# Optimization experiments

Measured on AMD Instinct MI355X. Metric: run time of the kernel, lower is better.

Reference implementation:

```python
import math
import jax
import jax.numpy as jnp
from jax import lax
import numpy as np


D_MODEL = 1024
BATCH = 8
SEQ = 4096
DEPTH = 2

GRID_W = 64
CTX_LEN = 256
EPS = 1e-6
ROPE_BASE = 10000.0

BR_WIDTH = D_MODEL // 2
A_DK = 128
A_DV = 128
A_HEADS = BR_WIDTH // A_DK
A_WIDTH = A_HEADS * A_DV
A_CONV = 5
A_CHUNK = 64
B_HD = 64
B_Q_HEADS = BR_WIDTH // B_HD
B_KV_HEADS = B_Q_HEADS // 4
B_WIDTH = B_Q_HEADS * B_HD
WINDOW = 128
B_BLOCK = 128
C_HD = 128
C_HEADS = BR_WIDTH // C_HD
C_WIDTH = C_HEADS * C_HD
C_CHUNK = 64
N_BRANCH = 3

SPLIT_SIZES = (3 * A_WIDTH, A_WIDTH, 2 * A_HEADS, 2 * A_HEADS,
               B_Q_HEADS * B_HD, 2 * B_KV_HEADS * B_HD, B_WIDTH,
               3 * C_WIDTH, C_WIDTH, N_BRANCH * D_MODEL)
SPLIT_POINTS = tuple(int(v) for v in np.cumsum(SPLIT_SIZES)[:-1])
IN_WIDTH = int(sum(SPLIT_SIZES))


def rms_norm(x, w):
    xf = x.astype(jnp.float32)
    y = xf * lax.rsqrt(jnp.mean(xf * xf, axis=-1, keepdims=True) + EPS)
    return (y * w.astype(jnp.float32)).astype(x.dtype)


def l2_normalize(x):
    xf = x.astype(jnp.float32)
    return xf * lax.rsqrt(jnp.sum(xf * xf, axis=-1, keepdims=True) + EPS)


def to_heads(x, h):
    b, t, _ = x.shape
    return x.reshape(b, t, h, -1).transpose(0, 2, 1, 3)


def from_heads(x):
    b, h, t, d = x.shape
    return x.transpose(0, 2, 1, 3).reshape(b, t, h * d)


def flip_t(a):
    return jnp.flip(a, axis=2)


def rope_angles(pos, n_freq):
    inv = ROPE_BASE ** (-jnp.arange(n_freq, dtype=jnp.float32) / n_freq)
    return pos[:, None] * inv[None, :]


def apply_rot(x, ang):
    x1, x2 = jnp.split(x, 2, axis=-1)
    cos = jnp.cos(ang).astype(x.dtype)
    sin = jnp.sin(ang).astype(x.dtype)
    return jnp.concatenate([x1 * cos - x2 * sin, x1 * sin + x2 * cos], axis=-1)


def apply_axial(x, ang_r, ang_c):
    half = x.shape[-1] // 2
    return jnp.concatenate([apply_rot(x[..., :half], ang_r), apply_rot(x[..., half:], ang_c)], axis=-1)


def short_conv(x, w):
    k = w.shape[0]
    p = k // 2
    return lax.conv_general_dilated(x, w[:, None, :].astype(x.dtype), window_strides=(1,),
                                    padding=[(p, p)], dimension_numbers=('NWC', 'WIO', 'NWC'),
                                    feature_group_count=x.shape[-1])


def gated_delta_chunk(q, k, v, g, beta, s0):
    b, h, t, dk = q.shape
    dv = v.shape[-1]
    c = A_CHUNK
    n = t // c
    q = q.reshape(b, h, n, c, dk)
    k = k.reshape(b, h, n, c, dk)
    v = v.reshape(b, h, n, c, dv)
    g = jnp.cumsum(g.reshape(b, h, n, c), axis=-1)
    beta = beta.reshape(b, h, n, c)
    incl = jnp.tril(jnp.ones((c, c), dtype=bool))
    strict = jnp.tril(jnp.ones((c, c), dtype=bool), -1)
    decay = jnp.exp(jnp.where(incl, g[..., :, None] - g[..., None, :], -jnp.inf))
    kb = k * beta[..., None]
    lmat = jnp.where(strict, jnp.einsum('bhnid,bhnjd->bhnij', kb, k) * decay, 0.0)
    eye = jnp.eye(c, dtype=jnp.float32)
    tinv = lax.linalg.triangular_solve(lmat + eye, jnp.broadcast_to(eye, lmat.shape),
                                       left_side=True, lower=True)
    u = jnp.einsum('bhnij,bhnjd->bhnid', tinv, v * beta[..., None])
    w = jnp.einsum('bhnij,bhnjd->bhnid', tinv, kb * jnp.exp(g)[..., None])
    qk = jnp.einsum('bhnid,bhnjd->bhnij', q, k) * decay
    q_dec = q * jnp.exp(g)[..., None]
    g_last = g[..., -1]
    k_tail = k * jnp.exp(g_last[..., None] - g)[..., None]

    def step(state, inp):
        u_n, w_n, qk_n, qd_n, kt_n, gl_n = inp
        v_new = u_n - jnp.einsum('bhcd,bhde->bhce', w_n, state)
        o_n = jnp.einsum('bhcd,bhde->bhce', qd_n, state) + jnp.einsum('bhij,bhje->bhie', qk_n, v_new)
        state = state * jnp.exp(gl_n)[..., None, None] + jnp.einsum('bhcd,bhce->bhde', kt_n, v_new)
        return state, o_n

    mv = lambda a: jnp.moveaxis(a, 2, 0)
    s_fin, o = lax.scan(step, s0, (mv(u), mv(w), mv(qk), mv(q_dec), mv(k_tail), mv(g_last)))
    return jnp.moveaxis(o, 0, 2).reshape(b, h, t, dv), s_fin


def delta_prep(qkv, b_raw, a_raw, conv_w, a_log, dt_bias):
    qkv = jax.nn.silu(short_conv(qkv, conv_w))
    q, k, v = jnp.split(qkv, 3, axis=-1)
    q = l2_normalize(to_heads(q, A_HEADS)) * (A_DK ** -0.5)
    k = l2_normalize(to_heads(k, A_HEADS))
    v = to_heads(v, A_HEADS).astype(jnp.float32)
    beta = jax.nn.sigmoid(b_raw.astype(jnp.float32)).transpose(0, 2, 1)
    g = -jnp.exp(a_log.astype(jnp.float32))[None, :, None] * jax.nn.softplus(
        (a_raw.astype(jnp.float32) + dt_bias.astype(jnp.float32)).transpose(0, 2, 1))
    return q, k, v, beta, g


def bidir_delta(q, k, v, beta, g, s0_f, s0_b):
    h = A_HEADS
    o_f, s_f = gated_delta_chunk(q, k, v, g[:, :h], beta[:, :h], s0_f)
    o_b, s_b = gated_delta_chunk(flip_t(q), flip_t(k), flip_t(v), flip_t(g[:, h:]), flip_t(beta[:, h:]), s0_b)
    return o_f + flip_t(o_b), s_f, s_b


def gated_head_rmsnorm(o, z, w):
    o = o * lax.rsqrt(jnp.mean(o * o, axis=-1, keepdims=True) + EPS) * w.astype(jnp.float32)
    return (from_heads(o) * jax.nn.silu(z.astype(jnp.float32))).astype(z.dtype)


def window_attention(q, k, v, k_ctx, v_ctx, sink):
    b, t, hq, dh = q.shape
    hkv = k.shape[2]
    grp = hq // hkv
    blk = B_BLOCK
    nb = t // blk
    l = k_ctx.shape[1]
    scale = dh ** -0.5
    qb = q.reshape(b, nb, blk, hkv, grp, dh)
    pad = ((0, 0), (blk, blk), (0, 0), (0, 0))
    kp = jnp.pad(k, pad).reshape(b, nb + 2, blk, hkv, dh)
    vp = jnp.pad(v, pad).reshape(b, nb + 2, blk, hkv, dh)
    kw = jnp.concatenate([kp[:, :-2], kp[:, 1:-1], kp[:, 2:]], axis=2)
    vw = jnp.concatenate([vp[:, :-2], vp[:, 1:-1], vp[:, 2:]], axis=2)
    s_win = jnp.einsum('bnqhgd,bnkhd->bnhgqk', qb, kw).astype(jnp.float32) * scale
    s_ctx = jnp.einsum('bnqhgd,blhd->bnhgql', qb, k_ctx).astype(jnp.float32) * scale
    rel = jnp.arange(3 * blk)[None, :] - blk - jnp.arange(blk)[:, None]
    kpos = jnp.arange(nb)[:, None] * blk - blk + jnp.arange(3 * blk)[None, :]
    valid = (jnp.abs(rel) <= WINDOW)[None] & ((kpos >= 0) & (kpos < t))[:, None, :]
    s_win = jnp.where(valid[None, :, None, None], s_win, -jnp.inf)
    sink_s = jnp.broadcast_to(sink.astype(jnp.float32).reshape(1, 1, hkv, grp, 1, 1), s_win.shape[:-1] + (1,))
    p = jax.nn.softmax(jnp.concatenate([sink_s, s_ctx, s_win], axis=-1), axis=-1)
    p_ctx = p[..., 1:1 + l].astype(v.dtype)
    p_win = p[..., 1 + l:].astype(v.dtype)
    o = (jnp.einsum('bnhgql,blhd->bnqhgd', p_ctx, v_ctx)
         + jnp.einsum('bnhgqk,bnkhd->bnqhgd', p_win, vw))
    return o.reshape(b, t, hq * dh)


def context_attention(q, k, v, sink):
    b, l, hq, dh = q.shape
    hkv = k.shape[2]
    grp = hq // hkv
    qg = q.reshape(b, l, hkv, grp, dh)
    s = jnp.einsum('bqhgd,bkhd->bhgqk', qg, k).astype(jnp.float32) * (dh ** -0.5)
    sink_s = jnp.broadcast_to(sink.astype(jnp.float32).reshape(1, hkv, grp, 1, 1), s.shape[:-1] + (1,))
    p = jax.nn.softmax(jnp.concatenate([sink_s, s], axis=-1), axis=-1)[..., 1:]
    o = jnp.einsum('bhgqk,bkhd->bqhgd', p.astype(v.dtype), v)
    return o.reshape(b, l, hq * dh)


def retention_chunk(q, k, v, log_gamma, s0):
    b, h, t, dk = q.shape
    dv = v.shape[-1]
    c = C_CHUNK
    n = t // c
    q = q.reshape(b, h, n, c, dk)
    k = k.reshape(b, h, n, c, dk)
    v = v.reshape(b, h, n, c, dv)
    idx = jnp.arange(c, dtype=jnp.float32)
    lg = log_gamma.astype(jnp.float32)[:, None]
    incl = jnp.tril(jnp.ones((c, c), dtype=bool))
    dmask = jnp.exp(jnp.where(incl, (idx[:, None] - idx[None, :]) * lg[:, :, None], -jnp.inf))
    o_inner = jnp.einsum('bhnij,bhnje->bhnie',
                         jnp.einsum('bhnid,bhnjd->bhnij', q, k) * dmask[None, :, None], v)
    q_dec = q * jnp.exp((idx + 1.0) * lg)[None, :, None, :, None]
    k_dec = k * jnp.exp((c - 1.0 - idx) * lg)[None, :, None, :, None]
    chunk_dec = jnp.exp(c * lg)[None, :, :, None]

    def step(state, inp):
        qd_n, kd_n, v_n = inp
        o_n = jnp.einsum('bhcd,bhde->bhce', qd_n, state)
        state = state * chunk_dec + jnp.einsum('bhcd,bhce->bhde', kd_n, v_n)
        return state, o_n

    mv = lambda a: jnp.moveaxis(a, 2, 0)
    s_fin, o_cross = lax.scan(step, s0, (mv(q_dec), mv(k_dec), mv(v)))
    o = o_inner + jnp.moveaxis(o_cross, 0, 2)
    return o.reshape(b, h, t, dv), s_fin


def retention_prep(qkv, ang):
    q, k, v = jnp.split(qkv, 3, axis=-1)
    q = to_heads(q, C_HEADS).astype(jnp.float32)
    k = to_heads(k, C_HEADS).astype(jnp.float32) * (C_HD ** -0.5)
    v = to_heads(v, C_HEADS).astype(jnp.float32)
    if ang is not None:
        q = apply_rot(q, ang)
        k = apply_rot(k, ang)
    return q, k, v


def bidir_retention(q, k, v, log_gamma, s0_f, s0_b):
    h = C_HEADS
    o_f, s_f = retention_chunk(q, k, v, log_gamma[:h], s0_f)
    o_b, s_b = retention_chunk(flip_t(q), flip_t(k), flip_t(v), log_gamma[h:], s0_b)
    return o_f + flip_t(o_b), s_f, s_b


def retention_out(o, z, w):
    mu = jnp.mean(o, axis=-1, keepdims=True)
    var = jnp.mean(jnp.square(o - mu), axis=-1, keepdims=True)
    o = from_heads((o - mu) * lax.rsqrt(var + EPS)) * w.astype(jnp.float32)
    return (o * jax.nn.silu(z.astype(jnp.float32))).astype(z.dtype)


def merge_branches(y_a, y_b, y_c, logits, w_br, w_o):
    g_a, g_b, g_c = jnp.split(jax.nn.sigmoid(logits), 3, axis=-1)
    merged = g_a * (y_a @ w_br[0]) + g_b * (y_b @ w_br[1]) + g_c * (y_c @ w_br[2])
    return merged @ w_o

# ... rest of the reference not shown
```

## Files before the change

### kernel.hip

```cpp
#ifndef CPU_EMU
#include <hip/hip_runtime.h>
#include <hip/hip_cooperative_groups.h>
#include <cstdio>
#include <cstdint>
namespace cg = cooperative_groups;
#define DEVI __device__ __forceinline__
#define HD __host__ __device__ __forceinline__
#define CFENCE() asm volatile("" ::: "memory")
#define LAUNDER(x) asm volatile("" : "+v"(x))
#define SCHEDB() __builtin_amdgcn_sched_barrier(0)
#else
#define CFENCE() do {} while (0)
#define LAUNDER(x) do {} while (0)
#define SCHEDB() do {} while (0)
#include <cstring>
#include <cmath>
#include <cstdio>
#include <cstdint>
#include <cstddef>
#define DEVI inline
#define HD inline
#endif

#ifndef CPU_EMU
// ... 137 lines not shown
    v.G = (float*)(ws + WS_G); v.BETA = (float*)(ws + WS_BETA); v.CTX1 = (float*)(ws + WS_CTX1);
    v.XN = (bf16_t*)(ws + WS_XN); v.AQKV = (bf16_t*)(ws + WS_AQKV); v.CQKV = (bf16_t*)(ws + WS_CQKV); v.BQ = (bf16_t*)(ws + WS_BQ); v.BKV = (bf16_t*)(ws + WS_BKV);
    v.PA = (bf16_t*)(ws + WS_PA); v.PC = (bf16_t*)(ws + WS_PC); v.Y = v.AQKV; v.Z = v.CQKV; v.L = v.CQKV; v.MRG = v.XN; v.T = (bf16_t*)(ws + WS_T); v.HALO = (bf16_t*)(ws + WS_HALO);
    v.PAb[0] = (bf16_t*)outbuf; v.PCb[0] = (bf16_t*)outbuf + (size_t)MT * 512; v.PAb[1] = (bf16_t*)(ws + WS_PB1); v.PCb[1] = (bf16_t*)(ws + WS_PB1) + (size_t)ML * 512;
    return v;
}

HD int map_g1(int n) { return n < 1536 ? n : (n < 2048 ? 2064 + (n - 1536) : (n < 2304 ? 2576 + (n - 2048) : 3344 + (n - 2304))); }
HD int map_z(int n) { return n < 512 ? 1536 + n : (n < 1024 ? 2832 + (n - 512) : 4880 + (n - 1024)); }

DEVI float wave_sum(float v, int lane) {
#pragma unroll
    for (int o = 32; o >= 1; o >>= 1) v += shfl_f(v, lane ^ o);
    return v;
}
template <int W> DEVI float grp_sum(float v, int lane) {
#pragma unroll
    for (int o = W / 2; o >= 1; o >>= 1) v += shfl_f(v, lane ^ o);
    return v;
}
DEVI f32x4 ldg4(const float* p) { f32x4 v; __builtin_memcpy(&v, p, 16); return v; }
DEVI void stg4(float* p, const f32x4& v) { __builtin_memcpy(p, &v, 16); }

DEVI void prep_tile(const Ctx& cx, LQ unsigned char* lds, const float* src, int ld, int srccol0, int k0, bf16_t* dst, int K, int n0) {
    const int wave = RFL(cx.tid >> 6), lane = cx.tid & 63;
    LQ float* tl = (LQ float*)(lds + wave * 16640);
    { const int r = lane >> 4, c4 = (lane & 15) * 4; f32x4 w[16];
#pragma unroll
      for (int i = 0; i < 16; ++i) w[i] = ldg4(src + (size_t)(k0 + r + 4 * i) * ld + srccol0 + c4);
#pragma unroll
      for (int i = 0; i < 16; ++i)
#pragma unroll
          for (int e = 0; e < 4; ++e) tl[(r + 4 * i) * 65 + c4 + e] = w[i][e]; }
    WSYNC();
    { const int kc = (lane & 7) * 8;
#pragma unroll
      for (int i = 0; i < 8; ++i) { const int n = (lane >> 3) + 8 * i; float a[8];
#pragma unroll
          for (int e = 0; e < 8; ++e) a[e] = tl[(kc + e) * 65 + n];
          *(U4*)(dst + (size_t)(n0 + n) * K + k0 + kc) = pack8(a); } }
    WSYNC();
}
DEVI void phase_prep_w(const Ctx& cx, const Params& p, LQ unsigned char* lds, int l) {
    const Views v = make_views(p.ws);
    constexpr int T1 = (N1 / 64) * 16, TZ = (NZ / 64) * 16, TM = (NMG / 64) * 16, TB = 3 * 16 * 8, TO = 16 * 16, TL = T1 + TZ + TM + TB + TO;
    for (int t = RFL(cx.tid >> 6) * cx.nblk + cx.bid; t < TL; t += 8 * cx.nblk) {
        int r = t;
        const float* win = p.w_in + (size_t)l * DM * INW;
        if (r < T1) { const int nt = r / 16, kt = r % 16; prep_tile(cx, lds, win, INW, map_g1(nt * 64), kt * 64, v.W1, DM, nt * 64); continue; } r -= T1;
        if (r < TZ) { const int nt = r / 16, kt = r % 16; prep_tile(cx, lds, win, INW, map_z(nt * 64), kt * 64, v.WZ, DM, nt * 64); continue; } r -= TZ;
        if (r < TM) { const int nt = r / 16, kt = r % 16; prep_tile(cx, lds, win, INW, 5392 + nt * 64, kt * 64, v.WM, DM, nt * 64); continue; } r -= TM;
        if (r < TB) { const int br = r / 128, r2 = r % 128, nt = r2 / 8, kt = r2 % 8; prep_tile(cx, lds, p.w_branch + ((size_t)l * 3 + br) * 512 * DM, DM, nt * 64, kt * 64, v.WB + (size_t)br * DM * 512, 512, nt * 64); continue; } r -= TB;
        { const int nt = r / 16, kt = r % 16; prep_tile(cx, lds, p.w_out + (size_t)l * DM * DM, DM, nt * 64, kt * 64, v.WO, DM, nt * 64); }
    }
}
DEVI void phase_prep(const Ctx& cx, const Params& p, LQ unsigned char* lds) {
    const Views v = make_views(p.ws); const TI ti = thread_info(cx);
    phase_prep_w(cx, p, lds, 0);
    long tb = ti.id; LAUNDER(tb);
    for (long i = tb; i < (long)NLAYER * 16 * DM; i += ti.n) { const int l = (int)(i / (16 * DM)), j = (int)((i / DM) % 16), k = (int)(i % DM); v.WAB[i] = p.w_in[((size_t)l * DM + k) * INW + 2048 + j]; }
    LAUNDER(tb);
    for (long i = tb; i < 64 * 16; i += ti.n) { const int pos = (int)(i >> 4), f = (int)(i & 15); const float ang = (float)pos * powf(10000.0f, -(float)f / 16.0f); v.TAX[i] = cosf(ang); v.TAX[1024 + i] = sinf(ang); }
    LAUNDER(tb);
    for (long i = tb; i < (long)SEQ * 64; i += ti.n) { const int pos = (int)(i >> 6), f = (int)(i & 63); const float ang = (float)pos * powf(10000.0f, -(float)f / 64.0f); v.TRET[i] = cosf(ang); v.TRET[(size_t)SEQ * 64 + i] = sinf(ang); }
    {
        const int wave = RFL(cx.tid >> 6), lane = cx.tid & 63, nl = lane & 7, ks = lane >> 3;
        for (int it = wave * cx.nblk + cx.bid; it < NLAYER * (NB + 1) * 384; it += 8 * cx.nblk) {
            const int l = it / ((NB + 1) * 384), rem = it % ((NB + 1) * 384), b = rem / 384, n = (rem % 384) * 8 + nl;
            const float* cv = (b < NB ? p.c + (size_t)b * DM : p.c_ctx) + ks * 128;
            const float* w = p.w_ada + (size_t)l * DM * 3072 + (size_t)ks * 128 * 3072 + n;
            float acc = 0.f;
#pragma unroll 8
            for (int k = 0; k < 128; ++k) { const float cvk = cv[k]; acc += (cvk / (1.0f + FEXP(-cvk))) * w[(size_t)k * 3072]; }
            acc += shfl_f(acc, lane ^ 8); acc += shfl_f(acc, lane ^ 16); acc += shfl_f(acc, lane ^ 32);
            if (ks == 0) v.MOD[((size_t)l * (NB + 1) + b) * 3072 + n] = acc + p.b_ada[l * 3072 + n];
        }
    }
}

DEVI const float* xrow_in(const Params& p, const Views& v, int layer, int m) {
    if (layer == 0) return m < ML ? p.x + (size_t)m * DM : p.ctx + (size_t)(m - ML) * DM;
    return m < ML ? p.out + (size_t)m * DM : v.CTX1 + (size_t)(m - ML) * DM;
}
DEVI void phase_norm(const Ctx& cx, const Params& p, int layer) {
    const Views v = make_views(p.ws);
    const int wave = RFL(cx.tid >> 6), lane = cx.tid & 63;
    const float* nw = p.norm_w + layer * DM; const float* wab = v.WAB + (size_t)layer * 16 * DM;
    for (int qd = wave * cx.nblk + cx.bid; qd < MT / 4; qd += 8 * cx.nblk) {
        f32x4 xv[4][4];
#pragma unroll
        for (int r = 0; r < 4; ++r) { const int m = 4 * qd + r; const float* xr = xrow_in(p, v, layer, m); float ss = 0.f;
#pragma unroll
            for (int j = 0; j < 4; ++j) { xv[r][j] = ldg4(xr + 256 * j + 4 * lane); ss += xv[r][j][0] * xv[r][j][0] + xv[r][j][1] * xv[r][j][1] + xv[r][j][2] * xv[r][j][2] + xv[r][j][3] * xv[r][j][3]; }
            ss = wave_sum(ss, lane);
            const float rr = 1.0f / sqrtf(ss * (1.0f / DM) + EPSF);
            const int b = m < ML ? m / SEQ : NB; const float* mod = v.MOD + ((size_t)layer * (NB + 1) + b) * 3072;
#pragma unroll
            for (int j = 0; j < 4; ++j) { const int k0 = 256 * j + 4 * lane; const f32x4 n4 = ldg4(nw + k0), s4 = ldg4(mod + 1024 + k0), h4 = ldg4(mod + k0);
#pragma unroll
                for (int e = 0; e < 4; ++e) xv[r][j][e] = xv[r][j][e] * rr * n4[e] * (1.0f + s4[e]) + h4[e];
                unsigned long long w = (unsigned long long)pk2(xv[r][j][0], xv[r][j][1]) | ((unsigned long long)pk2(xv[r][j][2], xv[r][j][3]) << 32);
                *(unsigned long long*)(v.XN + (size_t)m * DM + k0) = w; } }
        float mine[4] = {0.f, 0.f, 0.f, 0.f};
#pragma unroll 2
        for (int jj = 0; jj < 16; ++jj) { float a[4] = {0.f, 0.f, 0.f, 0.f};
#pragma unroll
            for (int j = 0; j < 4; ++j) { const f32x4 w4 = ldg4(wab + jj * DM + 256 * j + 4 * lane);
#pragma unroll
                for (int r = 0; r < 4; ++r) a[r] += xv[r][j][0] * w4[0] + xv[r][j][1] * w4[1] + xv[r][j][2] * w4[2] + xv[r][j][3] * w4[3]; }
#pragma unroll
            for (int r = 0; r < 4; ++r) { a[r] = wave_sum(a[r], lane); if (lane == jj) mine[r] = a[r]; } }
#pragma unroll
        for (int r = 0; r < 4; ++r) { const size_t m = (size_t)4 * qd + r;
            if (lane < 8) v.BETA[m * 8 + lane] = sigmoidf_(mine[r]);
            else if (lane < 16) v.G[m * 8 + lane - 8] = -expf(p.a_log[layer * 8 + lane - 8]) * softplusf_(mine[r] + p.a_dt_bias[layer * 8 + lane - 8]); }
    }
}

template <int PRB = 0> DEVI void phase_conv(const Ctx& cx, const Params& p, int layer) {
    const Views v = make_views(p.ws); const TI ti = thread_info(cx);
    const float* cw = p.a_conv_w + (size_t)layer * 5 * 1536;
    for (long it = ti.id; it < (long)(MT / 64) * 768; it += ti.n) {
        const int gch = (int)(it / 768), c = 2 * (int)(it % 768);
        const bool lat = gch < ML / 64; const int ci = lat ? gch % NCH_L : (gch - ML / 64) % NCH_C; const bool first = ci == 0, last = ci == (lat ? NCH_L : NCH_C) - 1;
        bf16_t* col = v.AQKV + (size_t)gch * 64 * 1536 + c;
        float wa[5], wb[5];
#pragma unroll
        for (int j = 0; j < 5; ++j) { wa[j] = cw[j * 1536 + c]; wb[j] = cw[j * 1536 + c + 1]; }
        unsigned xw[68];
        xw[0] = first ? 0u : *(const unsigned*)(v.HALO + ((size_t)(gch - 1) * 4 + 2) * 1536 + c); xw[1] = first ? 0u : *(const unsigned*)(v.HALO + ((size_t)(gch - 1) * 4 + 3) * 1536 + c);
        xw[66] = last ? 0u : *(const unsigned*)(v.HALO + ((size_t)(gch + 1) * 4 + 0) * 1536 + c); xw[67] = last ? 0u : *(const unsigned*)(v.HALO + ((size_t)(gch + 1) * 4 + 1) * 1536 + c);
#pragma unroll
        for (int t = 0; t < 64; ++t) xw[2 + t] = *(const unsigned*)(col + (size_t)t * 1536);
#pragma unroll
        for (int t = 0; t < 64; ++t) {
            float ya = 0.f, yb = 0.f;
#pragma unroll
            for (int j = 0; j < 5; ++j) { ya += wa[j] * lo16(xw[t + j]); yb += wb[j] * hi16(xw[t + j]); }
            *(unsigned*)(col + (size_t)t * 1536) = pk2(ya / (1.0f + FEXP(-ya)), yb / (1.0f + FEXP(-yb))); }
    }
}

DEVI void phase_prep2(const Ctx& cx, const Params& p, int layer) {
    const Views v = make_views(p.ws);
    const int wave = RFL(cx.tid >> 6), lane = cx.tid & 63;
    for (int m = wave * cx.nblk + cx.bid; m < MT; m += 8 * cx.nblk) {
        {
            bf16_t* ptr = v.AQKV + (size_t)m * 1536 + 16 * lane; float f[16]; unpack8(*(const U4*)ptr, f); unpack8(*(const U4*)(ptr + 8), f + 8);
            float ss = 0.f;
#pragma unroll
            for (int e = 0; e < 16; ++e) ss += f[e] * f[e];
            ss = grp_sum<8>(ss, lane);
            const float sc = (1.0f / sqrtf(ss + EPSF)) * (lane < 32 ? 0.08838834764831845f : 1.0f);
#pragma unroll
            for (int e = 0; e < 16; ++e) f[e] *= sc;
            *(U4*)ptr = pack8(f); *(U4*)(ptr + 8) = pack8(f + 8);
        }
        if (m < ML && lane < 40) {
            const int t = m % SEQ, hh = lane >> 2, pu = lane & 3, half = pu >> 1, ch = pu & 1; const int pos = half == 0 ? t / GRIDW : t % GRIDW;
            bf16_t* ptr = (hh < 8 ? v.BQ + (size_t)m * 512 + hh * 64 : v.BKV + (size_t)m * 256 + (hh - 8) * 64) + half * 32 + ch * 8;
            float x1[8], x2[8]; unpack8(*(const U4*)ptr, x1); unpack8(*(const U4*)(ptr + 16), x2);
            const float* cs = v.TAX + pos * 16 + ch * 8; const float* sn = cs + 1024;
#pragma unroll
            for (int e = 0; e < 8; ++e) { const float a = x1[e], bb = x2[e]; x1[e] = a * cs[e] - bb * sn[e]; x2[e] = a * sn[e] + bb * cs[e]; }
            *(U4*)ptr = pack8(x1); *(U4*)(ptr + 16) = pack8(x2);
        }
        {
            const int which = lane >> 5, h = (lane >> 3) & 3, pu = lane & 7;
            bf16_t* ptr = v.CQKV + (size_t)m * 1536 + which * 512 + h * 128 + pu * 8;
            const float sc = which == 1 ? 0.08838834764831845f : 1.0f;
            if (m < ML) {
                float x1[8], x2[8]; unpack8(*(const U4*)ptr, x1); unpack8(*(const U4*)(ptr + 64), x2);
                const float* cs = v.TRET + (size_t)(m % SEQ) * 64 + pu * 8; const float* sn = cs + (size_t)SEQ * 64;
#pragma unroll
                for (int e = 0; e < 8; ++e) { const float a = x1[e] * sc, bb = x2[e] * sc; x1[e] = a * cs[e] - bb * sn[e]; x2[e] = a * sn[e] + bb * cs[e]; }
                *(U4*)ptr = pack8(x1); *(U4*)(ptr + 64) = pack8(x2);
            } else if (which == 1) {
                float x1[8], x2[8]; unpack8(*(const U4*)ptr, x1); unpack8(*(const U4*)(ptr + 64), x2);
#pragma unroll
                for (int e = 0; e < 8; ++e) { x1[e] *= sc; x2[e] *= sc; }
                *(U4*)ptr = pack8(x1); *(U4*)(ptr + 64) = pack8(x2);
            }
        }
    }
}

DEVI void phase_y(const Ctx& cx, const Params& p, int layer) {
    const Views v = make_views(p.ws, p.out);
    const int wave = RFL(cx.tid >> 6), lane = cx.tid & 63;
    const int mrows = layer == 0 ? MT : ML;
    for (int m = wave * cx.nblk + cx.bid; m < mrows; m += 8 * cx.nblk) {
        const int c0 = 8 * lane; float o[8], z[8], y[8];
        {   unpack8(*(const U4*)(v.PA + (size_t)m * 512 + c0), o); unpack8(*(const U4*)(v.PAb[layer] + (size_t)m * 512 + c0), z);
#pragma unroll
            for (int e = 0; e < 8; ++e) o[e] += z[e];
            unpack8(*(const U4*)(v.Z + (size_t)m * 1536 + c0), z);
            float ss = 0.f;
#pragma unroll
// ... 9 lines not shown
            *(U4*)(v.Y + ((size_t)MT + m) * 512 + c0) = pack8(y); }
        {   unpack8(*(const U4*)(v.PC + (size_t)m * 512 + c0), o); unpack8(*(const U4*)(v.PCb[layer] + (size_t)m * 512 + c0), z);
#pragma unroll
            for (int e = 0; e < 8; ++e) o[e] += z[e];
            unpack8(*(const U4*)(v.Z + (size_t)m * 1536 + 1024 + c0), z);
            float sm = 0.f;
#pragma unroll
            for (int e = 0; e < 8; ++e) sm += o[e];
            const float mu = grp_sum<16>(sm, lane) * (1.0f / 128.0f); float qv = 0.f;
#pragma unroll
            for (int e = 0; e < 8; ++e) { o[e] -= mu; qv += o[e] * o[e]; }
            const float rs = 1.0f / sqrtf(grp_sum<16>(qv, lane) * (1.0f / 128.0f) + EPSF);
            const float* w = p.c_norm_w + layer * 512 + c0;
#pragma unroll
            for (int e = 0; e < 8; ++e) y[e] = o[e] * rs * w[e] * (z[e] / (1.0f + FEXP(-z[e])));
            *(U4*)(v.Y + ((size_t)2 * MT + m) * 512 + c0) = pack8(y); }
    }
}

DEVI void phase_final(const Ctx& cx, const Params& p) {
    const int wave = RFL(cx.tid >> 6), lane = cx.tid & 63;
    for (int m = wave * cx.nblk + cx.bid; m < ML; m += 8 * cx.nblk) {
        float* xr = p.out + (size_t)m * DM; f32x4 xv[4]; float ss = 0.f;
#pragma unroll
        for (int j = 0; j < 4; ++j) { xv[j] = ldg4(xr + 256 * j + 4 * lane); ss += xv[j][0] * xv[j][0] + xv[j][1] * xv[j][1] + xv[j][2] * xv[j][2] + xv[j][3] * xv[j][3]; }
        ss = wave_sum(ss, lane);
        const float r = 1.0f / sqrtf(ss * (1.0f / DM) + EPSF);
#pragma unroll
        for (int j = 0; j < 4; ++j) { const f32x4 w4 = ldg4(p.final_norm_w + 256 * j + 4 * lane); f32x4 o4;
#pragma unroll
            for (int e = 0; e < 4; ++e) o4[e] = xv[j][e] * r * w4[e];
            stg4(xr + 256 * j + 4 * lane, o4); }
    }
}

DEVI bf16x8 ld8g(const bf16_t* p) { bf16x8 v; __builtin_memcpy(&v, p, 16); return v; }
DEVI bf16x8 ld8l(LQ const unsigned char* p) { return *(LQ const bf16x8*)p; }
DEVI bf16x8 ld44l(LQ const unsigned char* p) { i64x2 t; t[0] = *(LQ const long long*)p; t[1] = *(LQ const long long*)(p + 32); return __builtin_bit_cast(bf16x8, t); }
DEVI f32x4 ld4fl(LQ const unsigned char* p) { return *(LQ const f32x4*)p; }
DEVI bf16x8 packb(const f32x4& x0, const f32x4& x1) { u32x4 t; t[0] = pk2(x0[0], x0[1]); t[1] = pk2(x0[2], x0[3]); t[2] = pk2(x1[0], x1[1]); t[3] = pk2(x1[2], x1[3]); return __builtin_bit_cast(bf16x8, t); }
DEVI float wave_incl_scan(float v, int lane) {
#pragma unroll
    for (int d = 1; d < 64; d <<= 1) { const float t = shfl_f(v, lane - d < 0 ? 0 : lane - d); if (lane >= d) v += t; }
    return v;
}
DEVI int chain_row0(int b, int dir, int n) {
    if (n < NCH_C) { const int c = dir ? NCH_C - 1 - n : n; return ML + b * CTXL + 64 * c; }
    int c = n - NCH_C; if (dir) c = NCH_L - 1 - c; return b * SEQ + 64 * c;
}

constexpr int TM_WAVE_BYTES = 16384 + 512;
DEVI void phase_tmat(const Ctx& cx, const Params& p, LQ unsigned char* lds, int layer) {
    const Views v = make_views(p.ws);
    const int wave = RFL(cx.tid >> 6), lane = cx.tid & 63, q = lane >> 4, c = lane & 15;
    LQ unsigned char* wl = lds + wave * TM_WAVE_BYTES;
    LQ float* Am = (LQ float*)wl; LQ float* tab = (LQ float*)(wl + 16384);
    const int nitem = (MT / 64) * 8;
    for (int item = wave * cx.nblk + cx.bid; item < nitem; item += 8 * cx.nblk) {
        const int gchunk = item >> 3, h = (item >> 1) & 3, dir = item & 1; const size_t m0 = (size_t)gchunk * 64;
        { const size_t m = m0 + (dir ? 63 - lane : lane); const float g = v.G[m * 8 + dir * 4 + h], be = v.BETA[m * 8 + dir * 4 + h];
          const float gc = wave_incl_scan(g, lane); tab[lane] = gc; tab[64 + lane] = be; v.GC[m * 8 + dir * 4 + h] = gc; }
        bf16x8 fr[4][4];
#pragma unroll
        for (int t = 0; t < 4; ++t) { const int row = 16 * t + c; const size_t m = m0 + (dir ? 63 - row : row);
#pragma unroll
            for (int s2 = 0; s2 < 4; ++s2) fr[t][s2] = ld8g(v.AQKV + m * 1536 + 512 + h * 128 + 32 * s2 + 8 * q); }
        WSYNC();
#pragma unroll
        for (int it = 0; it < 4; ++it)
#pragma unroll
            for (int jt = 0; jt <= it; ++jt) {
                f32x4 acc = {0.f, 0.f, 0.f, 0.f};
#pragma unroll
                for (int s2 = 0; s2 < 4; ++s2) acc = MFMA16(fr[it][s2], fr[jt][s2], acc);
                const int col = 16 * jt + c; const float gcol = tab[col];
#pragma unroll
                for (int r = 0; r < 4; ++r) { const int row = 16 * it + 4 * q + r;
                    Am[row * 64 + col] = row > col ? tab[64 + row] * acc[r] * FEXP(tab[row] - gcol) : 0.f; }
            }
        WSYNC();
        float x[64];
#pragma unroll
        for (int i = 0; i < 64; ++i) {
            float sacc = (i == lane) ? 1.f : 0.f;
#pragma unroll
            for (int j4 = 0; j4 < (i + 3) / 4; ++j4) { const f32x4 a4 = ld4fl((LQ const unsigned char*)(Am + i * 64 + j4 * 4));
#pragma unroll
                for (int e = 0; e < 4; ++e) if (4 * j4 + e < i) sacc -= a4[e] * x[4 * j4 + e]; }
            x[i] = sacc;
        }
        WSYNC();
        LQ bf16_t* Ti = (LQ bf16_t*)wl;
#pragma unroll
        for (int i = 0; i < 64; ++i) Ti[i * 64 + lane] = f2bf(x[i]);
        WSYNC();
        bf16_t* Tg = v.T + (size_t)item * 4096;
#pragma unroll
        for (int j = 0; j < 8; ++j) { const int piece = lane + 64 * j; *(U4*)(Tg + piece * 8) = ld16l(wl + piece * 16); }
        WSYNC();
    }
}

constexpr int SC_KB = 0, SC_QB = 17408, SC_TB = 34816, SC_PB = 44032, SC_VB = 53248, SC_SC = 62464, SC_BUF = 63744;
template <int MIX, int PF = 0> DEVI void scan_chain(const Ctx& cx, const Params& p, const Views& v, LQ unsigned char* lds, int layer, const int DIR, int b, int h, int half) {
    const int tid = cx.tid, wave = RFL(tid >> 6), lane = tid & 63, q = lane >> 4, c = lane & 15;
    const bool helper = wave >= 4; const int ht = tid - 256;
    const bf16_t* QKV = MIX == 0 ? v.AQKV : v.CQKV; bf16_t* PARK = DIR == 0 ? (MIX == 0 ? v.PA : v.PC) : (MIX == 0 ? v.PAb[layer] : v.PCb[layer]);
    const int rx = DIR ? 63 : 0;
    const float lgam = MIX == 1 ? -softplusf_(-p.c_decay[layer * 8 + DIR * 4 + h]) : 0.f;
    U4 kreg[4], qreg[4], treg[2], vreg[2]; float breg = 1.f, greg = 0.f, bsc = 1.f;
    auto hload = [&](int n) {
        const size_t m0 = (size_t)chain_row0(b, DIR, n);
        const bf16_t* base = QKV + m0 * 1536 + h * 128;
#pragma unroll
        for (int j = 0; j < 4; ++j) { const int piece = ht + 256 * j, row = piece >> 4, c16 = piece & 15; const int off = (row ^ rx) * 1536 + c16 * 8;
            kreg[j] = *(const U4*)(base + 512 + off); qreg[j] = *(const U4*)(base + off); }
        if (MIX == 0) { const bf16_t* Tg = v.T + ((size_t)(m0 / 64) * 8 + h * 2 + DIR) * 4096;
#pragma unroll
            for (int j = 0; j < 2; ++j) treg[j] = *(const U4*)(Tg + (ht + 256 * j) * 8); }
#pragma unroll
        for (int j = 0; j < 2; ++j) { const int piece = ht + 256 * j, row = piece >> 3, c8 = piece & 7; vreg[j] = *(const U4*)(base + 1024 + 64 * half + (row ^ rx) * 1536 + c8 * 8); }
        if (MIX == 0 && wave == 4) { const size_t m = m0 + (ht ^ rx); greg = v.GC[m * 8 + DIR * 4 + h]; breg = v.BETA[m * 8 + DIR * 4 + h]; bsc = v.GC[(m0 + (63 ^ rx)) * 8 + DIR * 4 + h]; }
    };
    auto hwrite = [&](int bufi) {
        LQ unsigned char* B = lds + bufi * SC_BUF;
#pragma unroll
        for (int j = 0; j < 4; ++j) { const int piece = ht + 256 * j, row = piece >> 4, c16 = piece & 15;
            st16l(B + SC_KB + row * 272 + c16 * 16, kreg[j]); st16l(B + SC_QB + row * 272 + c16 * 16, qreg[j]); }
#pragma unroll
        for (int j = 0; j < 2; ++j) { const int piece = ht + 256 * j, row = piece >> 3, c8 = piece & 7;
            if (MIX == 0) st16l(B + SC_TB + row * 144 + c8 * 16, treg[j]);
            st16l(B + SC_VB + row * 144 + c8 * 16, vreg[j]); }
        if (wave == 4) { LQ float* sc = (LQ float*)(B + SC_SC);
            float Gc, g63;
            if (MIX == 0) { Gc = greg; g63 = bsc; } else { Gc = (float)(ht + 1) * lgam; g63 = 64.f * lgam; }
            const float Gam = FEXP(Gc);
            sc[ht] = -breg * Gam; sc[64 + ht] = Gam; sc[128 + ht] = FEXP(g63 - Gc); sc[192 + ht] = Gc; sc[256 + ht] = breg; }
    };
    auto ptile = [&](LQ unsigned char* B, int it, int jt, bool zr) {
        LQ const float* sc = (LQ const float*)(B + SC_SC);
        f32x4 acc = {0.f, 0.f, 0.f, 0.f};
#pragma unroll
        for (int s2 = 0; s2 < 4; ++s2) acc = MFMA16(ld8l(B + SC_QB + (16 * it + c) * 272 + (32 * s2 + 8 * q) * 2), ld8l(B + SC_KB + (16 * jt + c) * 272 + (32 * s2 + 8 * q) * 2), acc);
        const int col = 16 * jt + c; const float gcol = sc[192 + col];
        const f32x4 grow = ld4fl(B + SC_SC + (192 + 16 * it + 4 * q) * 4);
#pragma unroll
        for (int r = 0; r < 4; ++r) { const int row = 16 * it + 4 * q + r;
            *(LQ bf16_t*)(B + SC_PB + row * 144 + col * 2) = f2bf(row >= col ? acc[r] * FEXP(grow[r] - gcol) : 0.f);
            if (zr) *(LQ bf16_t*)(B + SC_PB + row * 144 + (col + 16) * 2) = 0; }
    };
    auto hscore = [&](int bufi) {
        LQ unsigned char* B = lds + bufi * SC_BUF;
        if (wave == 4) { ptile(B, 0, 0, true); ptile(B, 1, 1, false); }
        else if (wave == 5) { ptile(B, 1, 0, false); ptile(B, 2, 2, true); ptile(B, 3, 3, false); }
        else if (wave == 6) { ptile(B, 2, 0, false); ptile(B, 2, 1, false); ptile(B, 3, 2, false); }
        else { ptile(B, 3, 0, false); ptile(B, 3, 1, false); }
    };
    LQ unsigned* hcnt = (LQ unsigned*)(lds + 2 * SC_BUF);
    if (tid == 256) *hcnt = 0u;
    LSYNC();
    if (helper) {
        unsigned htarget = 0u;
        auto hmeet = [&]() { LDSWAIT(); WSYNC(); htarget += 4u; if (lane == 0) lds_inc(hcnt); while (lds_peek(hcnt) < htarget) SPIN_YIELD(); CFENCE(); };
        hload(0); hwrite(0); hmeet(); hscore(0); if (NSTEP > 1) hload(1);
        LSYNC();
        for (int n = 0; n < NSTEP; ++n) {
            if (n + 1 < NSTEP) { hwrite((n + 1) & 1); hmeet(); hscore((n + 1) & 1); }
            if (n + 2 < NSTEP && !(PF & 1)) hload(n + 2);
            LSYNC();
        }
    } else {
        f32x4 St[8];
// ... 524 lines not shown
            for (int b = 0; b < 2; ++b)
#pragma unroll
                for (int m = 0; m < 4; ++m)
#pragma unroll
                    for (int n = 0; n < 2; ++n) acc[a][b][m][n] = (f32x4){0.f, 0.f, 0.f, 0.f};
        }
        cur = nxt; cA = nA; cB = nB; ++ui;
        if constexpr (ALIGN_EPI) { if (wr == 1) PG8_BAR; }
    }
    PG8_WAIT_V(0);
    if constexpr (!ALIGN_EPI) { if (wr == 0) PG8_BAR; }
    PG8_BAR;
#undef PG8_SA
#undef PG8_SB
#undef PG8_STAGE
#undef PG8_LDA
#undef PG8_LDB
#undef PG8_MMA
#undef PG8_WAIT_V
#undef PG8_WAIT_L
#undef PG8_BAR
#undef PG8_SCHED
}
}

template <class F> __device__ __forceinline__ void run_gemm8(PG8_LAS unsigned char* lds, const Ctx& cx, const bf16_t* A, const bf16_t* Bt, int M, int N, int K, const F& f) {
    pg8::Gemm g{A, Bt, M, N, K}; pg8::StaticOrder S; S.init(M, N, cx.nblk, cx.bid);
    pg8::Epi8<F> E{f};
    pg8::gemm_phase<pg8::Epi8<F>, pg8::StaticOrder, true, true>(lds, cx.tid, g, S, E);
}
template <class F> __device__ __forceinline__ void run_gemm4(PG8_LAS unsigned char* lds, const Ctx& cx, const bf16_t* A, const bf16_t* Bt, int M, int N, int K, const F& f) {
    pg8::Gemm g{A, Bt, M, N, K}; pg8::StaticOrder S; S.init(M, N, cx.nblk, cx.bid);
    pg8::Epi4L<F> E{f};
    pg8::gemm_phase<pg8::Epi4L<F>, pg8::StaticOrder, true, true>(lds, cx.tid, g, S, E);
}
__device__ __forceinline__ void run_gemm_branches(PG8_LAS unsigned char* lds, const Ctx& cx, const bf16_t* Y, const bf16_t* WBl, int mrows, const StMerge3& f, bf16_t*) {
    pg8::Gemm g{Y, WBl, 3 * MT, 3 * 1024, 512}; pg8::BranchOrder S; S.init(mrows, cx.nblk, cx.bid);
    pg8::EpiMergeCarry E{f.L, f.MRG};
    pg8::gemm_phase<pg8::EpiMergeCarry, pg8::BranchOrder, true, true>(lds, cx.tid, g, S, E);
}
__device__ __forceinline__ void run_gemm_logits(PG8_LAS unsigned char* lds, const Ctx& cx, const bf16_t* A, const bf16_t* Bt, int M, bf16_t* LT) {
    pg8::Gemm g{A, Bt, M, NMG, DM}; pg8::StaticOrder S; S.init(M, NMG, cx.nblk, cx.bid);
    pg8::Epi8T<pg8::SigTileStore> E{pg8::SigTileStore{LT}};
    pg8::gemm_phase<pg8::Epi8T<pg8::SigTileStore>, pg8::StaticOrder, true, true>(lds, cx.tid, g, S, E);
}
template <class F> __device__ __forceinline__ void run_gemm8L(PG8_LAS unsigned char* lds, const Ctx& cx, const bf16_t* A, const bf16_t* Bt, int M, int N, int K, const F& f) {
    pg8::Gemm g{A, Bt, M, N, K}; pg8::StaticOrder S; S.init(M, N, cx.nblk, cx.bid);
    pg8::Epi8L<F> E{f};
    pg8::gemm_phase<pg8::Epi8L<F>, pg8::StaticOrder, true, true>(lds, cx.tid, g, S, E);
}
#else
template <class F> void run_gemm8(unsigned char*, const Ctx&, const bf16_t* A, const bf16_t* Bt, int M, int N, int K, const F& f) {
#pragma omp parallel for schedule(dynamic, 8)
    for (int r = 0; r < M; ++r) for (int c0 = 0; c0 < N; c0 += 8) { float a[8];
        for (int e = 0; e < 8; ++e) { float s = 0.f; const bf16_t* ar = A + (size_t)r * K; const bf16_t* br = Bt + (size_t)(c0 + e) * K; for (int k = 0; k < K; ++k) s += bf2f(ar[k]) * bf2f(br[k]); a[e] = s; }
        f.st8(r, c0, a); }
}
inline void run_gemm_logits(unsigned char* l, const Ctx& c, const bf16_t* A, const bf16_t* Bt, int M, bf16_t* L) { run_gemm8(l, c, A, Bt, M, NMG, DM, StPlain{L, NMG}); }
inline void run_gemm_branches(unsigned char* l, const Ctx& c, const bf16_t* Y, const bf16_t* WBl, int mrows, const StMerge3& f, bf16_t*) {
    for (int br = 0; br < 3; ++br) run_gemm8(l, c, Y + (size_t)br * MT * 512, WBl + (size_t)br * DM * 512, mrows, DM, 512, StMerge{f.L, f.MRG, br}); }
template <class F> void run_gemm8L(unsigned char* l, const Ctx& c, const bf16_t* A, const bf16_t* Bt, int M, int N, int K, const F& f) { run_gemm8(l, c, A, Bt, M, N, K, f); }
template <class F> void run_gemm4(unsigned char*, const Ctx&, const bf16_t* A, const bf16_t* Bt, int M, int N, int K, const F& f) {
#pragma omp parallel for schedule(dynamic, 8)
    for (int r = 0; r < M; ++r) for (int c0 = 0; c0 < N; c0 += 4) { float a[4];
        for (int e = 0; e < 4; ++e) { float s = 0.f; const bf16_t* ar = A + (size_t)r * K; const bf16_t* br = Bt + (size_t)(c0 + e) * K; for (int k = 0; k < K; ++k) s += bf2f(ar[k]) * bf2f(br[k]); a[e] = s; }
        f.st4(r, c0, a); }
}
#endif

#ifndef PROBE_S
#define PROBE_S -1
#endif
constexpr int PPL = 11;
constexpr int NPHASE = 2 + PPL * NLAYER;
template <int PH> DEVI void run_phase_t(LQ unsigned char* lds, const Ctx& cx, const Params& p) {
    const Views v = make_views(p.ws, p.out);
    if constexpr (PH >= 100) { constexpr int layer = (PH - 100) / 10, kind = (PH - 100) % 10;
        if constexpr (kind == 0) phase_conv<0>(cx, p, layer); else if constexpr (kind == 1) phase_prep2(cx, p, layer); else phase_tmat(cx, p, lds, layer); }
    else if constexpr (PH == 0) { phase_prep(cx, p, lds); }
    else if constexpr (PH == NPHASE - 1) { phase_final(cx, p); }
    else {
        constexpr int layer = (PH - 1) / PPL, s = (PH - 1) % PPL;
        constexpr int mrows = layer == NLAYER - 1 ? ML : MT;
        if constexpr (s == 0) { phase_norm(cx, p, layer); if constexpr (layer > 0) { SYNC(); phase_prep_w(cx, p, lds, layer); } }
        else if constexpr (s == 1) run_gemm8(lds, cx, v.XN, v.W1, MT, N1, DM, StG1{v.AQKV, v.BQ, v.BKV, v.CQKV, v.HALO});
        else if constexpr (s == 2) phase_conv<0>(cx, p, layer);
        else if constexpr (s == 3) phase_prep2(cx, p, layer);
        else if constexpr (s == 4) { phase_tmat(cx, p, lds, layer); phase_attn<0>(cx, p, lds, layer); }
        else if constexpr (s == 5) phase_scan<0>(cx, p, lds, layer);
        else if constexpr (s == 6) run_gemm8(lds, cx, v.XN, v.WZ, mrows, NZ, DM, StPlain{v.Z, NZ});
        else if constexpr (s == 7) phase_y(cx, p, layer);
        else if constexpr (s == 8) run_gemm_logits(lds, cx, v.XN, v.WM, mrows, v.L);
        else if constexpr (s == 9) run_gemm_branches(lds, cx, v.Y, v.WB, mrows, StMerge3{v.L, v.MRG}, v.T);
        else run_gemm4(lds, cx, v.MRG, v.WO, mrows, DM, DM,
                       StResid{layer == 0 ? p.x : p.out, layer == 0 ? p.ctx : v.CTX1, p.out, v.CTX1, v.MOD + (size_t)layer * (NB + 1) * 3072});
    }
}
HD bool phase_is_gemm(int ph) { if (ph == 0 || ph == NPHASE - 1) return false; const int s = (ph - 1) % PPL; return s == 1 || s == 6 || s >= 8; }
#define MK_PHASE_LIST(X) X(0) X(1) X(2) X(3) X(4) X(5) X(6) X(7) X(8) X(9) X(10) X(11) X(12) X(13) X(14) X(15) X(16) X(17) X(18) X(19) X(20) X(21) X(22) X(23)
static_assert(NPHASE == 24, "phase list");
#ifdef CPU_EMU
inline void run_phase(unsigned char* lds, const Ctx& cx, const Params& p, int ph) {
    switch (ph) {
#define X(k) case k: run_phase_t<k>(lds, cx, p); break;
        MK_PHASE_LIST(X)
#undef X
    }
}
#endif

#ifndef CPU_EMU
constexpr int LDS_BYTES = 147456;
constexpr int LDS_BARST = 147392;
#define XB_TMO      128
#define XB_XCNT(j)  (256  + 64 * (j))
#define XB_XSUB(j)  (1280 + 64 * (j))
#define XB_XGEN(j)  (2304 + 64 * (j))
#define XB_TOP      3328
#define XB_TOPGEN   3392
#define XCD_BAR_WORDS 3456
#define XB_SPIN_CAP (1u << 22)
__device__ __forceinline__ unsigned xb_ld(unsigned* p)              { return __hip_atomic_load(p, __ATOMIC_RELAXED, __HIP_MEMORY_SCOPE_AGENT); }
__device__ __forceinline__ unsigned xb_add(unsigned* p, unsigned v) { return __hip_atomic_fetch_add(p, v, __ATOMIC_RELAXED, __HIP_MEMORY_SCOPE_AGENT); }
__device__ __forceinline__ unsigned xb_xcc_id() { return (unsigned)__builtin_amdgcn_s_getreg((3 << 11) | 20) & 0xFu; }
#define XB_SPIN(cond, bar) do { unsigned _sp = 0; while (cond) { __builtin_amdgcn_s_sleep(1); \
    if ((++_sp & 255u) == 0u) { if (xb_ld(&(bar)[XB_TMO])) break; if (_sp > XB_SPIN_CAP) { atomicAdd(&(bar)[XB_TMO], 1u); break; } } } } while (0)
struct XcdBarrier { unsigned* bar; unsigned x; volatile PG8_LAS unsigned* st; };
__device__ __forceinline__ void xcd_barrier_complete(unsigned* bar, unsigned x, unsigned G, unsigned& nloc, unsigned& nx) {
    unsigned sum, cnt, mine, sp = 0u;
    for (;;) {
        sum = 0u; cnt = 0u; mine = 0u;
#pragma unroll
        for (unsigned j = 0; j < 16; ++j) { const unsigned c = xb_ld(&bar[XB_XCNT(j)]); sum += c; cnt += (c > 0u) ? 1u : 0u; mine = (j == x) ? c : mine; }
        if (sum == G) break;
        __builtin_amdgcn_s_sleep(1);
        if ((++sp & 255u) == 0u) { if (xb_ld(&bar[XB_TMO])) break; if (sp > XB_SPIN_CAP) { atomicAdd(&bar[XB_TMO], 1u); break; } }
    }
    nloc = mine > 0u ? mine : 1u; nx = cnt > 0u ? cnt : 1u;
}
__device__ __forceinline__ void xcd_barrier(const XcdBarrier& b, int tid, unsigned G) {
    asm volatile("s_waitcnt vmcnt(0)" ::: "memory");
    __syncthreads();
    if (tid == 0) {
        unsigned* bar = b.bar;
        __builtin_amdgcn_s_waitcnt(0);
        unsigned nloc = b.st[0], nx = b.st[1];
        if (nloc == 0u) { xcd_barrier_complete(bar, b.x, G, nloc, nx); b.st[0] = nloc; b.st[1] = nx; }
        const unsigned old = xb_add(&bar[XB_XSUB(b.x)], 1u);
        const unsigned gen = old / nloc;
        if (old + 1u == (gen + 1u) * nloc) {
            __builtin_amdgcn_fence(__ATOMIC_RELEASE, "agent");
            asm volatile("s_waitcnt vmcnt(0)" ::: "memory");
            const unsigned og = xb_add(&bar[XB_TOP], 1u);
            const unsigned tg = og / nx;
            if (og + 1u == (tg + 1u) * nx) xb_add(&bar[XB_TOPGEN], 1u);
            else XB_SPIN(xb_ld(&bar[XB_TOPGEN]) == tg, bar);
            __builtin_amdgcn_fence(__ATOMIC_ACQUIRE, "agent");
            xb_add(&bar[XB_XGEN(b.x)], 1u);
            asm volatile("s_waitcnt vmcnt(0)" ::: "memory");
        } else {
            XB_SPIN(xb_ld(&bar[XB_XGEN(b.x)]) == gen, bar);
            __builtin_amdgcn_fence(__ATOMIC_ACQUIRE, "agent");
            asm volatile("s_waitcnt vmcnt(0)" ::: "memory");
        }
    }
    __syncthreads();
}

__device__ __forceinline__ void load_args(Params& pl, const Params& p) {
#if defined(__HIP_DEVICE_COMPILE__)
    const __attribute__((address_space(4))) unsigned long long* q4 = (const __attribute__((address_space(4))) unsigned long long*)__builtin_amdgcn_kernarg_segment_ptr();
    asm volatile("" : "+s"(q4) :: "memory");
    unsigned long long w[sizeof(Params) / 8];
#pragma unroll
    for (int i = 0; i < (int)(sizeof(Params) / 8); ++i) w[i] = q4[i];
    __builtin_memcpy(&pl, w, sizeof(Params));
#else
    pl = p;
#endif
}
__global__ void __launch_bounds__(512, 2) mk_fwd(Params p) {
    extern __shared__ __attribute__((aligned(16))) unsigned char lds_raw[];
    PG8_LAS unsigned char* lds = (PG8_LAS unsigned char*)lds_raw;
    cg::grid_group grid = cg::this_grid();
    const int ph_lo = p.ph_lo, ph_hi = p.ph_hi;
    const int wave_s = __builtin_amdgcn_readfirstlane((int)threadIdx.x >> 6);
    volatile PG8_LAS unsigned* bst = (volatile PG8_LAS unsigned*)(lds + LDS_BARST);
    if (threadIdx.x < 2) bst[threadIdx.x] = 0u;
    __syncthreads();
    XcdBarrier bar; bar.bar = (unsigned*)p.ws; bar.x = xb_xcc_id(); bar.st = bst;
    if (threadIdx.x == 0) (void)xb_add(&bar.bar[XB_XCNT(bar.x)], 1u);
#define X(k) if (k >= 100 || (ph_lo <= k && k < ph_hi)) { \
        Params pl; load_args(pl, p); \
        unsigned zl = 0u; asm volatile("" : "+v"(zl)); Ctx cx; cx.tid = wave_s * 64 + (int)__builtin_amdgcn_mbcnt_hi(~0u, __builtin_amdgcn_mbcnt_lo(~0u, zl)); cx.bid = (int)blockIdx.x; cx.nblk = (int)gridDim.x; \
        asm volatile("" : "+v"(cx.tid)); asm volatile("" : "+s"(cx.bid), "+s"(cx.nblk)); \
        run_phase_t<k>(lds, cx, pl); \
        if (k >= 100 || k + 1 < ph_hi) { if (k == 0) grid.sync(); else { unsigned z0 = 0u; asm volatile("" : "+v"(z0)); const int t2 = wave_s * 64 + (int)__builtin_amdgcn_mbcnt_hi(~0u, __builtin_amdgcn_mbcnt_lo(~0u, z0)); xcd_barrier(bar, t2, gridDim.x); } } }
    MK_PHASE_LIST(X)
#undef X
}

#ifndef MK_SINGLE
#define MK_SINGLE 1
#endif
extern "C" void kernel_launch(void* const* d_in, const int* in_sizes, int n_in, void* d_out, int out_size, void* d_ws, size_t ws_size, hipStream_t stream) {
    static int grid = 0;
    if (grid == 0) {
        if (n_in != 18 || in_sizes[0] != ML * DM || out_size != ML * DM || ws_size < (size_t)512 * MiB) { fprintf(stderr, "kernel_launch: unexpected shapes (n_in %d, in0 %d, out %d, ws %zu < %zu)\n", n_in, n_in > 0 ? in_sizes[0] : -1, out_size, ws_size, (size_t)WS_END); grid = -1; return; }
        int dev = 0, cus = 0, per_cu = 0;
        if (hipGetDevice(&dev) != hipSuccess || hipDeviceGetAttribute(&cus, hipDeviceAttributeMultiprocessorCount, dev) != hipSuccess) { grid = -1; return; }
        if (hipFuncSetAttribute((const void*)mk_fwd, hipFuncAttributeMaxDynamicSharedMemorySize, LDS_BYTES) != hipSuccess) { fprintf(stderr, "kernel_launch: hipFuncSetAttribute failed\n"); grid = -1; return; }
        if (hipOccupancyMaxActiveBlocksPerMultiprocessor(&per_cu, (const void*)mk_fwd, 512, LDS_BYTES) != hipSuccess || per_cu < 1) { fprintf(stderr, "kernel_launch: occupancy query says %d\n", per_cu); (void)hipGetLastError(); grid = -1; return; }
        grid = cus;
    }
    if (grid < 0) return;
    if (hipMemsetAsync(d_ws, 0, 16384, stream) != hipSuccess) { fprintf(stderr, "kernel_launch: memset failed\n"); return; }
    Params p{};
    const float** pp = (const float**)&p;
    for (int i = 0; i < 18; ++i) pp[i] = (const float*)d_in[i];
    p.out = (float*)d_out; p.ws = (unsigned char*)d_ws;
#if MK_SINGLE
    p.ph_lo = 0; p.ph_hi = NPHASE;
    { void* args[] = {&p}; hipError_t e = hipLaunchCooperativeKernel((const void*)mk_fwd, dim3(grid), dim3(512), args, LDS_BYTES, stream);
      if (e != hipSuccess) fprintf(stderr, "cooperative launch failed: %s\n", hipGetErrorString(e)); }
#else
    for (int ph = 0; ph < NPHASE; ++ph) {
        p.ph_lo = ph; p.ph_hi = ph + 1;
        void* args[] = {&p}; hipError_t e = hipLaunchCooperativeKernel((const void*)mk_fwd, dim3(grid), dim3(512), args, LDS_BYTES, stream);
        if (e != hipSuccess) { fprintf(stderr, "cooperative launch %d failed: %s\n", ph, hipGetErrorString(e)); break; }
    }
#endif
}
#endif
```

Baseline: 3.312 ms.

## Cache norm projection weights in LDS, split triangular solve accumulators, drop cg grid sync

Result: faster. 3.217 ms, median of 2 (-2.9%).

```diff
diff --git a/kernel.hip b/kernel.hip
--- a/kernel.hip
+++ b/kernel.hip
@@ -243,38 +243,48 @@
     if (layer == 0) return m < ML ? p.x + (size_t)m * DM : p.ctx + (size_t)(m - ML) * DM;
     return m < ML ? p.out + (size_t)m * DM : v.CTX1 + (size_t)(m - ML) * DM;
 }
-DEVI void phase_norm(const Ctx& cx, const Params& p, int layer) {
+DEVI void phase_norm(const Ctx& cx, const Params& p, LQ unsigned char* lds, int layer) {
     const Views v = make_views(p.ws);
-    const int wave = RFL(cx.tid >> 6), lane = cx.tid & 63;
+    const int tid = cx.tid, wave = RFL(tid >> 6), lane = tid & 63;
     const float* nw = p.norm_w + layer * DM; const float* wab = v.WAB + (size_t)layer * 16 * DM;
-    for (int qd = wave * cx.nblk + cx.bid; qd < MT / 4; qd += 8 * cx.nblk) {
-        f32x4 xv[4][4];
-#pragma unroll
-        for (int r = 0; r < 4; ++r) { const int m = 4 * qd + r; const float* xr = xrow_in(p, v, layer, m); float ss = 0.f;
-#pragma unroll
-            for (int j = 0; j < 4; ++j) { xv[r][j] = ldg4(xr + 256 * j + 4 * lane); ss += xv[r][j][0] * xv[r][j][0] + xv[r][j][1] * xv[r][j][1] + xv[r][j][2] * xv[r][j][2] + xv[r][j][3] * xv[r][j][3]; }
-            ss = wave_sum(ss, lane);
-            const float rr = 1.0f / sqrtf(ss * (1.0f / DM) + EPSF);
-            const int b = m < ML ? m / SEQ : NB; const float* mod = v.MOD + ((size_t)layer * (NB + 1) + b) * 3072;
-#pragma unroll
-            for (int j = 0; j < 4; ++j) { const int k0 = 256 * j + 4 * lane; const f32x4 n4 = ldg4(nw + k0), s4 = ldg4(mod + 1024 + k0), h4 = ldg4(mod + k0);
-#pragma unroll
-                for (int e = 0; e < 4; ++e) xv[r][j][e] = xv[r][j][e] * rr * n4[e] * (1.0f + s4[e]) + h4[e];
-                unsigned long long w = (unsigned long long)pk2(xv[r][j][0], xv[r][j][1]) | ((unsigned long long)pk2(xv[r][j][2], xv[r][j][3]) << 32);
-                *(unsigned long long*)(v.XN + (size_t)m * DM + k0) = w; } }
-        float mine[4] = {0.f, 0.f, 0.f, 0.f};
+    LQ float* WL = (LQ float*)lds; LQ float* AMl = WL + 16 * DM; LQ float* SHl = AMl + DM;
+    for (int i = tid; i < 4 * DM; i += 512) *(LQ f32x4*)(WL + 4 * i) = ldg4(wab + 4 * i);
+    const int nq = MT / 4, qlo = (int)((long)cx.bid * nq / cx.nblk), qhi = (int)((long)(cx.bid + 1) * nq / cx.nblk);
+    int q0 = qlo;
+    while (q0 < qhi) {
+        const int m0 = 4 * q0, b = m0 < ML ? m0 / SEQ : NB, mend = m0 < ML ? (b + 1) * SEQ : MT; const int q1 = mend / 4 < qhi ? mend / 4 : qhi;
+        const float* mod = v.MOD + ((size_t)layer * (NB + 1) + b) * 3072;
+        SYNC();
+        for (int k = tid; k < DM; k += 512) { AMl[k] = nw[k] * (1.0f + mod[1024 + k]); SHl[k] = mod[k]; }
+        SYNC();
+        for (int qd = q0 + wave; qd < q1; qd += 8) {
+            f32x4 xv[4][4];
+#pragma unroll
+            for (int r = 0; r < 4; ++r) { const int m = 4 * qd + r; const float* xr = xrow_in(p, v, layer, m); float ss = 0.f;
+#pragma unroll
+                for (int j = 0; j < 4; ++j) { xv[r][j] = ldg4(xr + 256 * j + 4 * lane); ss += xv[r][j][0] * xv[r][j][0] + xv[r][j][1] * xv[r][j][1] + xv[r][j][2] * xv[r][j][2] + xv[r][j][3] * xv[r][j][3]; }
+                ss = wave_sum(ss, lane);
+                const float rr = 1.0f / sqrtf(ss * (1.0f / DM) + EPSF);
+#pragma unroll
+                for (int j = 0; j < 4; ++j) { const int k0 = 256 * j + 4 * lane; const f32x4 a4 = *(LQ const f32x4*)(AMl + k0), h4 = *(LQ const f32x4*)(SHl + k0);
+                    xv[r][j] = xv[r][j] * rr * a4 + h4;
+                    unsigned long long w = (unsigned long long)pk2(xv[r][j][0], xv[r][j][1]) | ((unsigned long long)pk2(xv[r][j][2], xv[r][j][3]) << 32);
+                    *(unsigned long long*)(v.XN + (size_t)m * DM + k0) = w; } }
+            float mine[4] = {0.f, 0.f, 0.f, 0.f};
 #pragma unroll 2
-        for (int jj = 0; jj < 16; ++jj) { float a[4] = {0.f, 0.f, 0.f, 0.f};
-#pragma unroll
-            for (int j = 0; j < 4; ++j) { const f32x4 w4 = ldg4(wab + jj * DM + 256 * j + 4 * lane);
-#pragma unroll
-                for (int r = 0; r < 4; ++r) a[r] += xv[r][j][0] * w4[0] + xv[r][j][1] * w4[1] + xv[r][j][2] * w4[2] + xv[r][j][3] * w4[3]; }
-#pragma unroll
-            for (int r = 0; r < 4; ++r) { a[r] = wave_sum(a[r], lane); if (lane == jj) mine[r] = a[r]; } }
-#pragma unroll
-        for (int r = 0; r < 4; ++r) { const size_t m = (size_t)4 * qd + r;
-            if (lane < 8) v.BETA[m * 8 + lane] = sigmoidf_(mine[r]);
-            else if (lane < 16) v.G[m * 8 + lane - 8] = -expf(p.a_log[layer * 8 + lane - 8]) * softplusf_(mine[r] + p.a_dt_bias[layer * 8 + lane - 8]); }
+            for (int jj = 0; jj < 16; ++jj) { float a[4] = {0.f, 0.f, 0.f, 0.f};
+#pragma unroll
+                for (int j = 0; j < 4; ++j) { const f32x4 w4 = *(LQ const f32x4*)(WL + jj * DM + 256 * j + 4 * lane);
+#pragma unroll
+                    for (int r = 0; r < 4; ++r) a[r] += xv[r][j][0] * w4[0] + xv[r][j][1] * w4[1] + xv[r][j][2] * w4[2] + xv[r][j][3] * w4[3]; }
+#pragma unroll
+                for (int r = 0; r < 4; ++r) { a[r] = wave_sum(a[r], lane); if (lane == jj) mine[r] = a[r]; } }
+#pragma unroll
+            for (int r = 0; r < 4; ++r) { const size_t m = (size_t)4 * qd + r;
+                if (lane < 8) v.BETA[m * 8 + lane] = sigmoidf_(mine[r]);
+                else if (lane < 16) v.G[m * 8 + lane - 8] = -expf(p.a_log[layer * 8 + lane - 8]) * softplusf_(mine[r] + p.a_dt_bias[layer * 8 + lane - 8]); }
+        }
+        q0 = q1;
     }
 }
 
@@ -450,12 +460,12 @@
         float x[64];
 #pragma unroll
         for (int i = 0; i < 64; ++i) {
-            float sacc = (i == lane) ? 1.f : 0.f;
+            float sa[4] = {(i == lane) ? 1.f : 0.f, 0.f, 0.f, 0.f};
 #pragma unroll
             for (int j4 = 0; j4 < (i + 3) / 4; ++j4) { const f32x4 a4 = ld4fl((LQ const unsigned char*)(Am + i * 64 + j4 * 4));
 #pragma unroll
-                for (int e = 0; e < 4; ++e) if (4 * j4 + e < i) sacc -= a4[e] * x[4 * j4 + e]; }
-            x[i] = sacc;
+                for (int e = 0; e < 4; ++e) if (4 * j4 + e < i) sa[e] -= a4[e] * x[4 * j4 + e]; }
+            x[i] = (sa[0] + sa[1]) + (sa[2] + sa[3]);
         }
         WSYNC();
         LQ bf16_t* Ti = (LQ bf16_t*)wl;
@@ -1146,7 +1156,7 @@
     else {
         constexpr int layer = (PH - 1) / PPL, s = (PH - 1) % PPL;
         constexpr int mrows = layer == NLAYER - 1 ? ML : MT;
-        if constexpr (s == 0) { phase_norm(cx, p, layer); if constexpr (layer > 0) { SYNC(); phase_prep_w(cx, p, lds, layer); } }
+        if constexpr (s == 0) { phase_norm(cx, p, lds, layer); if constexpr (layer > 0) { SYNC(); phase_prep_w(cx, p, lds, layer); } }
         else if constexpr (s == 1) run_gemm8(lds, cx, v.XN, v.W1, MT, N1, DM, StG1{v.AQKV, v.BQ, v.BKV, v.CQKV, v.HALO});
         else if constexpr (s == 2) phase_conv<0>(cx, p, layer);
         else if constexpr (s == 3) phase_prep2(cx, p, layer);
@@ -1243,6 +1253,9 @@
     pl = p;
 #endif
 }
+#ifndef MK_USE_CG_SYNC
+#define MK_USE_CG_SYNC 0
+#endif
 __global__ void __launch_bounds__(512, 2) mk_fwd(Params p) {
     extern __shared__ __attribute__((aligned(16))) unsigned char lds_raw[];
     PG8_LAS unsigned char* lds = (PG8_LAS unsigned char*)lds_raw;
@@ -1259,7 +1272,7 @@
         unsigned zl = 0u; asm volatile("" : "+v"(zl)); Ctx cx; cx.tid = wave_s * 64 + (int)__builtin_amdgcn_mbcnt_hi(~0u, __builtin_amdgcn_mbcnt_lo(~0u, zl)); cx.bid = (int)blockIdx.x; cx.nblk = (int)gridDim.x; \
         asm volatile("" : "+v"(cx.tid)); asm volatile("" : "+s"(cx.bid), "+s"(cx.nblk)); \
         run_phase_t<k>(lds, cx, pl); \
-        if (k >= 100 || k + 1 < ph_hi) { if (k == 0) grid.sync(); else { unsigned z0 = 0u; asm volatile("" : "+v"(z0)); const int t2 = wave_s * 64 + (int)__builtin_amdgcn_mbcnt_hi(~0u, __builtin_amdgcn_mbcnt_lo(~0u, z0)); xcd_barrier(bar, t2, gridDim.x); } } }
+        if (k >= 100 || k + 1 < ph_hi) { if (k == 0 && MK_USE_CG_SYNC) grid.sync(); else { unsigned z0 = 0u; asm volatile("" : "+v"(z0)); const int t2 = wave_s * 64 + (int)__builtin_amdgcn_mbcnt_hi(~0u, __builtin_amdgcn_mbcnt_lo(~0u, z0)); xcd_barrier(bar, t2, gridDim.x); } } }
     MK_PHASE_LIST(X)
 #undef X
 }
```
